# Optimization experiments

Measured on AMD Instinct MI355X. Metric: run time of the kernel, lower is better.

## Reference

```python
"""Hybrid diffusion / flow-matching backbone: DEPTH layers over a latent token grid with a context prefix.

Inputs:
  x      (BATCH, SEQ, D_MODEL)      noisy latent tokens, flattened grid (row = t // GRID_W, col = t % GRID_W)
  c      (BATCH, D_MODEL)           per-sample conditioning vector (timestep + pooled condition)
  ctx    (BATCH, CTX_LEN, D_MODEL)  context tokens (un-noised prefix, no grid, no position)
  c_ctx  (D_MODEL,)                 learned constant conditioning vector for context tokens
  plus all per-layer parameters.
Output:
  (BATCH, SEQ, D_MODEL) latent stream after DEPTH layers.

Every layer: half-step SwiGLU -> token mixing -> half-step SwiGLU (macaron), each sub-layer
pre-RMSNorm + adaLN (shift, scale, gate). Even layers mix tokens with a GQA attention head group
(QK-norm, 2-D axial rotary) in parallel with a multi-scale pooling channel group (one combined input
projection, one output projection). Odd layers mix tokens with a chunked gMLP spatial-gating unit.
Context tokens pass through the same weights, modulated by c_ctx, and read only context tokens.
"""
import jax, jax.numpy as jnp
from jax import lax

D_MODEL = 1024
BATCH = 2
SEQ = 8192
DEPTH = 4

GRID_W = 64
CTX_LEN = 256
HEAD_DIM = 64
ATTN_WIDTH = D_MODEL // 2
N_Q_HEADS = ATTN_WIDTH // HEAD_DIM
N_KV_HEADS = 2
Q_GROUP = N_Q_HEADS // N_KV_HEADS
KV_WIDTH = N_KV_HEADS * HEAD_DIM
ATTN_SCALE = HEAD_DIM ** -0.5
Q_BLOCK = 128
ROPE_THETA = 10000.0
POOL_WINDOWS = (2, 4, 8, 16)
POOL_WIDTH = D_MODEL - ATTN_WIDTH
POOL_GROUP_DIM = POOL_WIDTH // len(POOL_WINDOWS)
IN_A_WIDTH = ATTN_WIDTH + 2 * KV_WIDTH + POOL_WIDTH
OUT_A_WIDTH = ATTN_WIDTH + POOL_WIDTH
CHUNK = 128
GMLP_WIDTH = D_MODEL
GMLP_GROUPS = 8
GMLP_GROUP_DIM = GMLP_WIDTH // GMLP_GROUPS
D_FF = 2816
N_MOD = 9
EPS = 1e-6
N_EVEN = (DEPTH + 1) // 2
N_ODD = DEPTH // 2


def rms_norm(x, g):
    xf = x.astype(jnp.float32)
    y = xf * lax.rsqrt(jnp.mean(xf * xf, axis=-1, keepdims=True) + EPS)
    return (y * g.astype(jnp.float32)).astype(x.dtype)


def modulate(x, g, shift, scale):
    return rms_norm(x, g) * (1 + scale) + shift


def swiglu(h, w13, w2):
    a, b = jnp.split(h @ w13, 2, axis=-1)
    return (jax.nn.silu(a) * b) @ w2


def half_ffn(x, g, shift, scale, gate, w13, w2):
    return x + 0.5 * gate * swiglu(modulate(x, g, shift, scale), w13, w2)


def axial_rope_tables(n_tokens, dtype):
    n_rows = n_tokens // GRID_W
    rows = jnp.repeat(jnp.arange(n_rows), GRID_W).astype(jnp.float32)
    cols = jnp.tile(jnp.arange(GRID_W), n_rows).astype(jnp.float32)
    half = HEAD_DIM // 2
    inv_freq = ROPE_THETA ** (-jnp.arange(0, half, 2, dtype=jnp.float32) / half)
    ang_r = rows[:, None] * inv_freq[None, :]
    ang_c = cols[:, None] * inv_freq[None, :]
    return (jnp.cos(ang_r).astype(dtype), jnp.sin(ang_r).astype(dtype),
            jnp.cos(ang_c).astype(dtype), jnp.sin(ang_c).astype(dtype))


def rope_half(x, cos, sin):
    x1, x2 = jnp.split(x, 2, axis=-1)
    cos = cos[None, :, None, :]
    sin = sin[None, :, None, :]
    return jnp.concatenate([x1 * cos - x2 * sin, x1 * sin + x2 * cos], axis=-1)


def apply_axial_rope(x, tabs):
    cr, sr, cc, sc = tabs
    xr, xc = jnp.split(x, 2, axis=-1)
    return jnp.concatenate([rope_half(xr, cr, sr), rope_half(xc, cc, sc)], axis=-1)


def gqa_attend(q, k, v):
    b, nq = q.shape[:2]
    qg = q.reshape(b, nq, N_KV_HEADS, Q_GROUP, HEAD_DIM)
    sc = jnp.einsum('bqhgd,bkhd->bhgqk', qg, k, preferred_element_type=jnp.float32) * ATTN_SCALE
    pr = jax.nn.softmax(sc, axis=-1).astype(v.dtype)
    return jnp.einsum('bhgqk,bkhd->bqhgd', pr, v).reshape(b, nq, ATTN_WIDTH)


def latent_attention(q, k_lat, v_lat, k_ctx, v_ctx):
    b, s = q.shape[:2]
    k_all = jnp.concatenate([k_ctx, k_lat], axis=1)
    v_all = jnp.concatenate([v_ctx, v_lat], axis=1)
    nb = s // Q_BLOCK
    qb = jnp.moveaxis(q.reshape(b, nb, Q_BLOCK, N_Q_HEADS, HEAD_DIM), 1, 0)
    ob = lax.map(lambda qblk: gqa_attend(qblk, k_all, v_all), qb)
    return jnp.moveaxis(ob, 0, 1).reshape(b, s, ATTN_WIDTH)


def project_a(h, w_in, qk_g):
    b, n = h.shape[:2]
    z = h @ w_in
    q = rms_norm(z[..., :ATTN_WIDTH].reshape(b, n, N_Q_HEADS, HEAD_DIM), qk_g[0])
    k = rms_norm(z[..., ATTN_WIDTH:ATTN_WIDTH + KV_WIDTH].reshape(b, n, N_KV_HEADS, HEAD_DIM), qk_g[1])
    v = z[..., ATTN_WIDTH + KV_WIDTH:ATTN_WIDTH + 2 * KV_WIDTH].reshape(b, n, N_KV_HEADS, HEAD_DIM)
    p = z[..., ATTN_WIDTH + 2 * KV_WIDTH:]
    return q, k, v, p


def project_ctx_kv(h, w_in, qk_g):
    b, n = h.shape[:2]
    z = h @ w_in[:, ATTN_WIDTH:ATTN_WIDTH + 2 * KV_WIDTH]
    k = rms_norm(z[..., :KV_WIDTH].reshape(b, n, N_KV_HEADS, HEAD_DIM), qk_g[1])
    v = z[..., KV_WIDTH:].reshape(b, n, N_KV_HEADS, HEAD_DIM)
    return k, v


def multiscale_pool(p, pool_w, pool_scale):
    n = p.shape[1]
    pf = p.astype(jnp.float32)
    cs = jnp.concatenate([jnp.zeros_like(pf[:, :1]), jnp.cumsum(pf, axis=1)], axis=1)
    t = jnp.arange(n)
    outs = []
    for gi, w in enumerate(POOL_WINDOWS):
        sl = slice(gi * POOL_GROUP_DIM, (gi + 1) * POOL_GROUP_DIM)
        lo = jnp.clip(t - w // 2, 0, n)
        hi = jnp.clip(t + w // 2, 0, n)
        csg = cs[..., sl]
        mean = (csg[:, hi] - csg[:, lo]) / (hi - lo).astype(jnp.float32)[None, :, None]
        outs.append((mean - pf[..., sl]).astype(p.dtype) @ pool_w[gi])
    return jnp.concatenate(outs, axis=-1) * pool_scale


def combine_a(attn, p, pool_w, pool_scale, w_out):
    return jnp.concatenate([attn, multiscale_pool(p, pool_w, pool_scale)], axis=-1) @ w_out


def mixer_c(h, w_in, v_g, w_sp, b_sp, w_out):
    b, n = h.shape[:2]
    z = jax.nn.gelu(h @ w_in)
    u, v = jnp.split(z, 2, axis=-1)
    v = rms_norm(v, v_g)
    vc = v.reshape(b, n // CHUNK, CHUNK, GMLP_GROUPS, GMLP_GROUP_DIM)
    sv = jnp.einsum('gpq,bnqgc->bnpgc', w_sp, vc) + b_sp.T[None, None, :, :, None]
    return (u * sv.reshape(b, n, GMLP_WIDTH)) @ w_out


def setup_inputs(seed: int = 0) -> dict:
    key = jax.random.key(seed)
    ks = jax.random.split(key, 20)
    f32 = jnp.float32

    def nrm(k, shape, fan_in):
        return jax.random.normal(k, shape, f32) * (fan_in ** -0.5)

    def gain(k, shape):
        return 1.0 + 0.05 * jax.random.normal(k, shape, f32)

    return {
        "x": jax.random.normal(ks[0], (BATCH, SEQ, D_MODEL), f32),
        "c": jax.random.normal(ks[1], (BATCH, D_MODEL), f32),
        "ctx": jax.random.normal(ks[2], (BATCH, CTX_LEN, D_MODEL), f32),
        "c_ctx": jax.random.normal(ks[3], (D_MODEL,), f32),
        "w_mod": 0.5 * nrm(ks[4], (DEPTH, D_MODEL, N_MOD * D_MODEL), D_MODEL),
        "b_mod": 0.01 * jax.random.normal(ks[5], (DEPTH, N_MOD * D_MODEL), f32),
        "norm_g": gain(ks[6], (DEPTH, 3, D_MODEL)),
        "ffn_w13": nrm(ks[7], (DEPTH, 2, D_MODEL, 2 * D_FF), D_MODEL),
        "ffn_w2": nrm(ks[8], (DEPTH, 2, D_FF, D_MODEL), D_FF),
        "w_in_a": nrm(ks[9], (N_EVEN, D_MODEL, IN_A_WIDTH), D_MODEL),
        "qk_norm_g": gain(ks[10], (N_EVEN, 2, HEAD_DIM)),
        "pool_w": nrm(ks[11], (N_EVEN, len(POOL_WINDOWS), POOL_GROUP_DIM, POOL_GROUP_DIM), POOL_GROUP_DIM),
        "pool_scale": gain(ks[12], (N_EVEN, POOL_WIDTH)),
        "w_out_a": nrm(ks[13], (N_EVEN, OUT_A_WIDTH, D_MODEL), OUT_A_WIDTH),
        "w_in_c": nrm(ks[14], (N_ODD, D_MODEL, 2 * GMLP_WIDTH), D_MODEL),
        "v_norm_g": gain(ks[15], (N_ODD, GMLP_WIDTH)),
        "w_sp": nrm(ks[16], (N_ODD, GMLP_GROUPS, CHUNK, CHUNK), CHUNK),
        "b_sp": gain(ks[17], (N_ODD, GMLP_GROUPS, CHUNK)),
        "w_out_c": nrm(ks[18], (N_ODD, GMLP_WIDTH, D_MODEL), GMLP_WIDTH),
    }


def reference(x, c, ctx, c_ctx, w_mod, b_mod, norm_g, ffn_w13, ffn_w2,
              w_in_a, qk_norm_g, pool_w, pool_scale, w_out_a,
              w_in_c, v_norm_g, w_sp, b_sp, w_out_c):
    b, s, d = x.shape
    rope_tabs = axial_rope_tables(s, x.dtype)
    silu_c = jax.nn.silu(c)
    silu_cc = jax.nn.silu(c_ctx)
    cs = ctx
    for i in range(DEPTH):
        m = (silu_c @ w_mod[i] + b_mod[i]).reshape(b, 1, N_MOD, d)
        reads_ctx = (i % 2 == 0)
        later_reads_ctx = any(j % 2 == 0 for j in range(i + 1, DEPTH))
        ctx_needed = reads_ctx or later_reads_ctx
        if ctx_needed:
            mc = (silu_cc @ w_mod[i] + b_mod[i]).reshape(1, 1, N_MOD, d)
            cs = half_ffn(cs, norm_g[i, 0], mc[:, :, 0], mc[:, :, 1], mc[:, :, 2],
                          ffn_w13[i, 0], ffn_w2[i, 0])
        x = half_ffn(x, norm_g[i, 0], m[:, :, 0], m[:, :, 1], m[:, :, 2], ffn_w13[i, 0], ffn_w2[i, 0])

        h = modulate(x, norm_g[i, 1], m[:, :, 3], m[:, :, 4])
        if i % 2 == 0:
            e = i // 2
            hc = modulate(cs, norm_g[i, 1], mc[:, :, 3], mc[:, :, 4])
            if later_reads_ctx:
                qc, kc, vc, pc = project_a(hc, w_in_a[e], qk_norm_g[e])
            else:
                kc, vc = project_ctx_kv(hc, w_in_a[e], qk_norm_g[e])
            q, k, v, p = project_a(h, w_in_a[e], qk_norm_g[e])
            q = apply_axial_rope(q, rope_tabs)
            k = apply_axial_rope(k, rope_tabs)
            attn = latent_attention(q, k, v, kc, vc)
            x = x + m[:, :, 5] * combine_a(attn, p, pool_w[e], pool_scale[e], w_out_a[e])
            if later_reads_ctx:
                attn_c = gqa_attend(qc, kc, vc)
                cs = cs + mc[:, :, 5] * combine_a(attn_c, pc, pool_w[e], pool_scale[e], w_out_a[e])
        else:
            o = i // 2
            x = x + m[:, :, 5] * mixer_c(h, w_in_c[o], v_norm_g[o], w_sp[o], b_sp[o], w_out_c[o])
            if later_reads_ctx:
                hc = modulate(cs, norm_g[i, 1], mc[:, :, 3], mc[:, :, 4])
                cs = cs + mc[:, :, 5] * mixer_c(hc, w_in_c[o], v_norm_g[o], w_sp[o], b_sp[o], w_out_c[o])

        if later_reads_ctx:
            cs = half_ffn(cs, norm_g[i, 2], mc[:, :, 6], mc[:, :, 7], mc[:, :, 8],
                          ffn_w13[i, 1], ffn_w2[i, 1])
        x = half_ffn(x, norm_g[i, 2], m[:, :, 6], m[:, :, 7], m[:, :, 8], ffn_w13[i, 1], ffn_w2[i, 1])
    return x
```

## Files before the change

### kernel.hip

```cpp
#include <hip/hip_runtime.h>
#include <hip/hip_cooperative_groups.h>
#include <hip/hip_bf16.h>
#include <cstdio>
#include <cstdint>
namespace cg = cooperative_groups;

#ifndef RESID_NBUF
#define RESID_NBUF 3
#endif
#ifndef MK_PER_PHASE
#define MK_PER_PHASE 0
#endif

#define LAS __attribute__((address_space(3)))
typedef unsigned short bf16_t;
typedef short bf16x8 __attribute__((ext_vector_type(8)));
typedef float f32x4 __attribute__((ext_vector_type(4)));
typedef float f32x2 __attribute__((ext_vector_type(2)));
typedef unsigned u32x4 __attribute__((ext_vector_type(4)));
typedef unsigned u32x2 __attribute__((ext_vector_type(2)));

constexpr int DM = 1024, SEQ = 8192, CTXL = 256, ML = 16384, MC = 512, MT = ML + MC, DFF = 2816, NFF = 5632;
constexpr int KVROWS = CTXL + SEQ;
constexpr int NMOD = 9 * DM;
// ... 496 lines not shown
}

template <int THRL> __device__ __forceinline__ void attn_unit(const bf16* Qu, const bf16* __restrict__ Kh, const bf16* __restrict__ Vh, const int NT, bf16* Ou, char* shm) {
    int tid_ = threadIdx.x; asm volatile("" : "+v"(tid_));
    const int tid = tid_, lane = tid & 63, r32 = lane & 31, hi = lane >> 5; const int wid = __builtin_amdgcn_readfirstlane(tid >> 6);
    const bf16* Qw = Qu + (long)(wid * QBLK) * QP;
    const unsigned lds0 = (unsigned)(uintptr_t)shm;
    float* wsf = (float*)(shm + LDS_WS) + wid * 64;
    const bf16* ksrc = Kh + (long)lane * KVP + wid * 8;
    const bf16* vsrc = Vh + (long)(16 * (wid & 3) + (lane >> 2)) * KVP + (wid >> 2) * 32 + (lane & 3) * 8;
    const unsigned kdst = lds0 + LDS_K + wid * 1024, vdst = lds0 + LDS_V + wid * 1024;
#define DMA_K(t, slot) glds16(ksrc + (long)(t) * KVBLK * KVP, (unsigned)__builtin_amdgcn_readfirstlane(kdst + (slot)))
#define DMA_V(t, slot) glds16(vsrc + (long)(t) * KVBLK * KVP, (unsigned)__builtin_amdgcn_readfirstlane(vdst + (slot)))
    const int vb0 = (int)(lds0 + LDS_V) + ((lane >> 4) & 1) * 32 + (lane & 3) * 8 + (4 * hi + ((lane & 15) >> 2)) * 64;
    const char* Kbase = shm + LDS_K; bf16x8 kf[8];
    const lds_cptr shm3 = (lds_cptr)shm; const lds_cptr kp0 = shm3 + LDS_K + hi * 1024 + r32 * 16; const lds_cptr vp0 = shm3 + LDS_V + ((lane >> 4) & 1) * 32 + (lane & 3) * 8 + (4 * hi + ((lane & 15) >> 2)) * 64;
    DMA_K(0, 0); DMA_V(0, 0); DMA_K(1, SLOTB);
    bf16x8 qr[4];
#pragma unroll
    for (int d0 = 0; d0 < 4; ++d0) qr[d0] = *reinterpret_cast<const bf16x8*>(&Qw[(long)r32 * QP + d0 * 16 + hi * 8]);
    float mhat = 0.f, l_reg = 0.f; f32x16 o[2]; o[0] = f32x16{}; o[1] = f32x16{}; f32x16 negm = f32x16{}; asm volatile("" : "+v"(negm));
    bool resc = false;
#define START(P0, P1) do { const float rm = rowmax(P0, P1); resc = false; \
    { const float dl = rm; mhat = fadd_s(mhat, dl); \
      _Pragma("unroll") for (int r = 0; r < 16; ++r) { P0[r] = fsub_s(P0[r], dl); P1[r] = fsub_s(P1[r], dl); } \
      _Pragma("unroll") for (int r = 0; r < 16; ++r) negm[r] = -mhat; asm volatile("" : "+v"(negm)); } \
    _Pragma("unroll") for (int r = 0; r < 16; ++r) P0[r] = __builtin_amdgcn_exp2f(P0[r]); } while (0)
#define RESC() do { if (resc) { asm volatile("s_waitcnt lgkmcnt(0)" ::: "memory"); \
      _Pragma("unroll") for (int d_ = 0; d_ < 2; ++d_) _Pragma("unroll") for (int r = 0; r < 16; ++r) o[d_][r] *= wsf[crow(r, hi)]; } } while (0)
    f32x16 pA0, pA1, pB0, pB1;
    int sl_prev = 0, sl_cur = 0, sl_next = SLOTB;
#define ROT() do { sl_prev = sl_cur; sl_cur = sl_next; sl_next = (sl_next == (NSLOT - 1) * SLOTB) ? 0 : sl_next + SLOTB; } while (0)
    DMA_K(2, 2 * SLOTB);
    WAIT_BAR(3);
    qkt(pA0, pA1, Kbase, qr, negm, r32, hi); asm volatile("s_nop 15\n\ts_nop 7" : "+v"(pA0), "+v"(pA1));
    START(pA0, pA1);
    _Pragma("unroll") for (int r = 0; r < 16; ++r) pA1[r] = __builtin_amdgcn_exp2f(pA1[r]);
    WAIT_BAR(0);
    DMA_K(3, 0); DMA_V(1, SLOTB);
    ROT();
    kload8(kf, kp0 + sl_cur);
    WAIT_BAR(2);
    s16x4 vlo[8], vhi[8]; u32x4 pw0, pw1, pw2, pw3;
#define PKW(P, B) cvtpk_s(P[B], P[B + 1])
#define PAF(k) __builtin_bit_cast(bf16x8, pw##k)
#define VFR(i) (bf16x8){vlo[i][0], vlo[i][1], vlo[i][2], vlo[i][3], vhi[i][0], vhi[i][1], vhi[i][2], vhi[i][3]}
#define PIN(x) asm volatile("" : "+v"(x))
#define MX3(a, b, c) __builtin_fmaxf(__builtin_fmaxf((a), (b)), (c))
#define GAPA(MF, A0, A1, A2, A3, W0, W1, PW) do { MF; sacc += A0; sacc += A1; sacc += A2; sacc += A3; PIN(sacc); W0; W1; PIN(PW); SBAR(); } while (0)
#define EX(v) __builtin_amdgcn_exp2f(v)
#define GAPB(MF, X, B) do { MF; X[B] = EX(X[B]); X[B + 1] = EX(X[B + 1]); X[B + 2] = EX(X[B + 2]); X[B + 3] = EX(X[B + 3]); PIN(X); SBAR(); } while (0)
#define VRD(i) do { vlo[i] = vtr(vp_ + (((i) >> 2) * 4096 + ((i) & 3) * 1024)); vhi[i] = vtr(vp_ + (((i) >> 2) * 4096 + ((i) & 3) * 1024 + 512)); } while (0)
#define KRD(G, j) do { if (G) { kload2(kf, kp0 + sl_next, j); SBAR(); } } while (0)
#define STEP(C0, C1, P0, P1, t, GK, GV, GL) do { SBAR(); \
    const lds_cptr vp_ = vp0 + sl_prev; \
    VRD(0); SBAR(); float sacc = (P0[0] + P0[1]); \
    GAPA(C0 = __builtin_amdgcn_mfma_f32_32x32x16_bf16(kf[0], qr[0], negm, 0, 0, 0), P0[2], P0[3], P0[4], P0[5],     pw0[0] = PKW(P0, 0), pw0[1] = PKW(P0, 2), pw0); \
    VRD(4); SBAR(); GAPA(C1 = __builtin_amdgcn_mfma_f32_32x32x16_bf16(kf[1], qr[0], negm, 0, 0, 0), P0[6], P0[7], P0[8], P0[9],     pw0[2] = PKW(P0, 4), pw0[3] = PKW(P0, 6), pw0); \
    VRD(1); SBAR(); GAPA(C0 = __builtin_amdgcn_mfma_f32_32x32x16_bf16(kf[2], qr[1], C0, 0, 0, 0),   P0[10], P0[11], P0[12], P0[13], pw1[0] = PKW(P0, 8), pw1[1] = PKW(P0, 10), pw1); \
    VRD(5); SBAR(); GAPA(C1 = __builtin_amdgcn_mfma_f32_32x32x16_bf16(kf[3], qr[1], C1, 0, 0, 0),   P0[14], P0[15], P1[0], P1[1],   pw1[2] = PKW(P0, 12), pw1[3] = PKW(P0, 14), pw1); \
    VRD(2); SBAR(); GAPA(C0 = __builtin_amdgcn_mfma_f32_32x32x16_bf16(kf[4], qr[2], C0, 0, 0, 0),   P1[2], P1[3], P1[4], P1[5],     pw2[0] = PKW(P1, 0), pw2[1] = PKW(P1, 2), pw2); \
    VRD(6); SBAR(); GAPA(C1 = __builtin_amdgcn_mfma_f32_32x32x16_bf16(kf[5], qr[2], C1, 0, 0, 0),   P1[6], P1[7], P1[8], P1[9],     pw2[2] = PKW(P1, 4), pw2[3] = PKW(P1, 6), pw2); \
    VRD(3); SBAR(); GAPA(C0 = __builtin_amdgcn_mfma_f32_32x32x16_bf16(kf[6], qr[3], C0, 0, 0, 0),   P1[10], P1[11], P1[12], P1[13], pw3[0] = PKW(P1, 8), pw3[1] = PKW(P1, 10), pw3); \
    VRD(7); SBAR(); GAPA(C1 = __builtin_amdgcn_mfma_f32_32x32x16_bf16(kf[7], qr[3], C1, 0, 0, 0),   P1[14], P1[15], 0.f, 0.f,       pw3[2] = PKW(P1, 12), pw3[3] = PKW(P1, 14), pw3); \
    l_reg += sacc; \
    if (GK) { DMA_K((t) + 3, sl_cur); } if (GV) { DMA_V((t) + 1, sl_next); } \
    { float a = MX3(C0[0], C0[1], C1[0]), b = MX3(C0[2], C0[3], C1[1]); a = MX3(a, C1[2], C1[3]); \
      _Pragma("unroll") for (int r = 4; r < 16; r += 4) { a = MX3(a, C0[r], C0[r + 1]); b = MX3(b, C0[r + 2], C0[r + 3]); a = MX3(a, C1[r], C1[r + 1]); b = MX3(b, C1[r + 2], C1[r + 3]); } \
      float rm = __builtin_fmaxf(a, b); { auto rr = __builtin_amdgcn_permlane32_swap(__float_as_uint(rm), __float_as_uint(rm), false, false); rm = __builtin_fmaxf(__uint_as_float(rr[0]), __uint_as_float(rr[1])); } \
      resc = false; \
      if (__builtin_expect(__any(rm > (float)THRL), 0)) { const float dl = __builtin_fmaxf(rm, 0.f); mhat += dl; \
        _Pragma("unroll") for (int r = 0; r < 16; ++r) { C0[r] -= dl; C1[r] -= dl; } \
        _Pragma("unroll") for (int r = 0; r < 16; ++r) negm[r] = -mhat; asm volatile("" : "+v"(negm)); \
        const float f = __builtin_amdgcn_exp2f(-dl); l_reg *= f; if (hi == 0) wsf[r32] = f; resc = true; } } \
    SBAR(); \
    GAPB(o[0] = __builtin_amdgcn_mfma_f32_32x32x16_bf16(PAF(0), VFR(0), o[0], 0, 0, 0), C0, 0); \
    GAPB(o[1] = __builtin_amdgcn_mfma_f32_32x32x16_bf16(PAF(0), VFR(4), o[1], 0, 0, 0), C0, 4); \
    KRD(GL, 0); GAPB(o[0] = __builtin_amdgcn_mfma_f32_32x32x16_bf16(PAF(1), VFR(1), o[0], 0, 0, 0), C0, 8); \
    KRD(GL, 1); GAPB(o[1] = __builtin_amdgcn_mfma_f32_32x32x16_bf16(PAF(1), VFR(5), o[1], 0, 0, 0), C0, 12); \
    KRD(GL, 2); GAPB(o[0] = __builtin_amdgcn_mfma_f32_32x32x16_bf16(PAF(2), VFR(2), o[0], 0, 0, 0), C1, 0); \
    KRD(GL, 3); GAPB(o[1] = __builtin_amdgcn_mfma_f32_32x32x16_bf16(PAF(2), VFR(6), o[1], 0, 0, 0), C1, 4); \
    GAPB(o[0] = __builtin_amdgcn_mfma_f32_32x32x16_bf16(PAF(3), VFR(3), o[0], 0, 0, 0), C1, 8); \
    GAPB(o[1] = __builtin_amdgcn_mfma_f32_32x32x16_bf16(PAF(3), VFR(7), o[1], 0, 0, 0), C1, 12); \
    } while (0)
    int t = 1;
    for (; t + 5 < NT; t += 2) {
        STEP(pB0, pB1, pA0, pA1, t, true, true, true);     WAIT_BAR(2); RESC(); ROT();
        STEP(pA0, pA1, pB0, pB1, t + 1, true, true, true); WAIT_BAR(2); RESC(); ROT();
    }
#define ENDW(tt) do { if ((tt) + 3 < NT) { WAIT_BAR(2); } else if ((tt) + 2 < NT) { WAIT_BAR(1); } else { WAIT_BAR(0); } } while (0)
    for (; t + 1 < NT; t += 2) {
        STEP(pB0, pB1, pA0, pA1, t, (t + 3 < NT), (t + 1 < NT), (t + 1 < NT));       ENDW(t);     RESC(); ROT();
        STEP(pA0, pA1, pB0, pB1, t + 1, (t + 4 < NT), (t + 2 < NT), (t + 2 < NT));   ENDW(t + 1); RESC(); ROT();
    }
    STEP(pB0, pB1, pA0, pA1, NT - 1, false, false, false); RESC();
    { float sacc = pB0[0] + pB0[1]; _Pragma("unroll") for (int r = 2; r < 16; ++r) sacc += pB0[r]; _Pragma("unroll") for (int r = 0; r < 16; ++r) sacc += pB1[r]; l_reg += sacc;
      pw0 = (u32x4){PKW(pB0, 0), PKW(pB0, 2), PKW(pB0, 4), PKW(pB0, 6)}; pw1 = (u32x4){PKW(pB0, 8), PKW(pB0, 10), PKW(pB0, 12), PKW(pB0, 14)}; pw2 = (u32x4){PKW(pB1, 0), PKW(pB1, 2), PKW(pB1, 4), PKW(pB1, 6)}; pw3 = (u32x4){PKW(pB1, 8), PKW(pB1, 10), PKW(pB1, 12), PKW(pB1, 14)};
      SBAR(); pv(o, vb0 + sl_cur, PAF(0), PAF(1), PAF(2), PAF(3)); }
#undef PKW
#undef PAF
#undef VFR
#undef PIN
#undef MX3
#undef GAPA
#undef GAPB
#undef EX
#undef VRD
#undef KRD
#undef STEP
#undef ENDW
    { auto rr = __builtin_amdgcn_permlane32_swap(__float_as_uint(l_reg), __float_as_uint(l_reg), false, false); l_reg = __uint_as_float(rr[0]) + __uint_as_float(rr[1]); }
    if (hi == 0) wsf[32 + r32] = l_reg; asm volatile("s_waitcnt lgkmcnt(0)" ::: "memory");
    float rli[16];
#pragma unroll
    for (int r = 0; r < 16; ++r) rli[r] = __builtin_amdgcn_rcpf(wsf[32 + crow(r, hi)]);
    bf16* Ow = Ou + (long)(wid * QBLK) * OP;
    { bf16* stg = (bf16*)(shm + LDS_OST) + wid * 2048;
#pragma unroll
      for (int r = 0; r < 16; ++r) { const int orow = crow(r, hi);
#pragma unroll
        for (int d0 = 0; d0 < 2; ++d0) stg[orow * 64 + d0 * 32 + r32] = __float2bfloat16(o[d0][r] * rli[r]); }
      asm volatile("s_waitcnt lgkmcnt(0)" ::: "memory");
#pragma unroll
      for (int i = 0; i < 4; ++i) { const int row = i * 8 + (lane >> 3), ch = lane & 7; const u32x4 v = *(const u32x4*)(stg + row * 64 + ch * 8); *(u32x4*)(Ow + (long)row * OP + ch * 8) = v; } }
    asm volatile("s_waitcnt lgkmcnt(0)\n\ts_barrier" ::: "memory");
#undef DMA_K
#undef DMA_V
#undef START
#undef RESC
#undef ROT
}
#undef SBAR
#undef WAIT_BAR
}

template <int KS> __device__ __forceinline__ void ctx_gemm_resid(LAS unsigned char* lds, const bf16_t* A, const bf16_t* Wt, const pg8::EpiResid& E, int tile) {
    int tid_ = threadIdx.x; asm volatile("" : "+v"(tid_));
    const int tid = tid_, lane = tid & 63, wave = __builtin_amdgcn_readfirstlane(tid >> 6), fr = lane & 15, fq = lane >> 4;
    constexpr int K = KS * 256;
    const int rt = tile >> 4, ct = tile & 15, row0 = ML + rt * 32, col0 = ct * 64;
    const bf16_t* ap = A + (size_t)(row0 + fr) * K + wave * (KS * 32) + 8 * fq;
    const bf16_t* bp = Wt + (size_t)(col0 + fr) * K + wave * (KS * 32) + 8 * fq;
    const int erow = row0 + (tid >> 4), ecol = col0 + 4 * (tid & 15);
    const f32x4 e_gate = *(const f32x4*)(E.gate + (size_t)2 * NMOD + ecol);
    f32x4 e_x;
    if (E.xin_bf) { const u32x2 w = *(const u32x2*)(E.xin_bf + (size_t)erow * DM + ecol); const f32x2 p0 = unpk_h2(w.x), p1 = unpk_h2(w.y); e_x = (f32x4){p0.x, p0.y, p1.x, p1.y}; }
    else e_x = *(const f32x4*)(E.xin_ctx + (size_t)(erow - ML) * DM + ecol);
    const f32x4 e_gs = E.gsn ? *(const f32x4*)(E.gsn + (size_t)2 * DM + ecol) : (f32x4){0.f, 0.f, 0.f, 0.f};
// ... 93 lines not shown
        const unsigned gen = old / nloc;
        if (old + 1u == (gen + 1u) * nloc) {
            __builtin_amdgcn_fence(__ATOMIC_RELEASE, "agent");
            asm volatile("s_waitcnt vmcnt(0)" ::: "memory");
            const unsigned og = xb_add(&bar[XB_TOP], 1u);
            const unsigned tg = og / nx;
            if (og + 1u == (tg + 1u) * nx) xb_add(&bar[XB_TOPGEN], 1u);
            else XB_SPIN(xb_ld(&bar[XB_TOPGEN]) == tg, bar);
            __builtin_amdgcn_fence(__ATOMIC_ACQUIRE, "agent");
            xb_add(&bar[XB_XGEN(b.x)], 1u);
            asm volatile("s_waitcnt vmcnt(0)" ::: "memory");
        } else {
            XB_SPIN(xb_ld(&bar[XB_XGEN(b.x)]) == gen, bar);
            __builtin_amdgcn_fence(__ATOMIC_ACQUIRE, "agent");
            asm volatile("s_waitcnt vmcnt(0)" ::: "memory");
        }
    }
    __syncthreads();
}

struct Args { const float* in[19]; float* out; unsigned char* ws; int ph_lo, ph_hi; };
enum { I_X = 0, I_C, I_CTX, I_CCTX, I_WMOD, I_BMOD, I_NORMG, I_W13, I_W2, I_WINA, I_QKG, I_POOLW, I_POOLS, I_WOUTA, I_WINC, I_VNG, I_WSP, I_BSP, I_WOUTC };

__device__ const float INVF[16] = {1.0f, 0.5623413324356079f, 0.3162277638912201f, 0.17782793939113617f, 0.10000000149011612f, 0.05623413249850273f, 0.03162277489900589f, 0.017782794311642647f,
    0.009999999776482582f, 0.005623413249850273f, 0.003162277629598975f, 0.0017782794311642647f, 0.0010000000474974513f, 0.000562341301701963f, 0.0003162277571391314f, 0.00017782794020604342f};

__device__ __forceinline__ void transpose_item(const float* W, int N, bf16_t* WT, int Kd, int k0, int n0, int dst_row0, LAS float* scr, int lane) {
    float tv[32];
#pragma unroll
    for (int i = 0; i < 32; ++i) { const int kk = 2 * i + (lane >> 5); tv[i] = W[(size_t)(k0 + kk) * N + n0 + (lane & 31)]; }
#pragma unroll
    for (int i = 0; i < 32; ++i) { const int kk = 2 * i + (lane >> 5); scr[kk * 33 + (lane & 31)] = tv[i]; }
    asm volatile("s_waitcnt lgkmcnt(0)" ::: "memory");
    const int c = lane & 7;
#pragma unroll
    for (int j = 0; j < 4; ++j) { const int n = (lane >> 3) + 8 * j; const LAS float* s = scr + (8 * c) * 33 + n;
        u32x4 o; o.x = cvt_pk_bf16(s[0 * 33], s[1 * 33]); o.y = cvt_pk_bf16(s[2 * 33], s[3 * 33]); o.z = cvt_pk_bf16(s[4 * 33], s[5 * 33]); o.w = cvt_pk_bf16(s[6 * 33], s[7 * 33]);
        *(u32x4*)(WT + (size_t)(dst_row0 + n) * Kd + k0 + 8 * c) = o; }
    asm volatile("s_waitcnt lgkmcnt(0)" ::: "memory");
}

__device__ __forceinline__ void convert_w13(const Args& a, LAS unsigned char* lds, int mx, int first, int nblk) {
    if ((int)blockIdx.x < first) return;
    int tid_ = threadIdx.x; asm volatile("" : "+v"(tid_));
    const int tid = tid_, lane = tid & 63, wave = __builtin_amdgcn_readfirstlane(tid >> 6);
    LAS float* scr = (LAS float*)(lds + wave * 16384);
    const int gw = ((int)blockIdx.x - first) * 8 + wave, NGW = nblk * 8;
    for (int r = gw; r < 16 * 176; r += NGW) {
        const int kb = r / 176, nb = r % 176, n0 = nb * 32, half = n0 / DFF, idx = n0 % DFF;
        transpose_item(a.in[I_W13] + (size_t)mx * DM * NFF, NFF, (bf16_t*)(a.ws + WS_W13 + (size_t)mx * SZ_W13), DM, kb * 64, n0, (idx >> 7) * 256 + half * 128 + (idx & 127), scr, lane);
    }
}

__device__ __forceinline__ void convert_w2(const Args& a, LAS unsigned char* lds, int mx, int first, int nblk) {
    if ((int)blockIdx.x < first) return;
    int tid_ = threadIdx.x; asm volatile("" : "+v"(tid_));
    const int tid = tid_, lane = tid & 63, wave = __builtin_amdgcn_readfirstlane(tid >> 6);
    LAS float* scr = (LAS float*)(lds + wave * 16384);
    const int gw = ((int)blockIdx.x - first) * 8 + wave, NGW = nblk * 8;
    for (int r = gw; r < 44 * 32; r += NGW) {
        const int kb = r / 32, nb = r % 32;
        transpose_item(a.in[I_W2] + (size_t)mx * DFF * DM, DM, (bf16_t*)(a.ws + WS_W2 + (size_t)mx * SZ_W2), DFF, kb * 64, nb * 32, nb * 32, scr, lane);
    }
}

__device__ __forceinline__ void phase_p0(const Args& a, LAS unsigned char* lds) {
    unsigned char* ws = a.ws;
    int tid_ = threadIdx.x; asm volatile("" : "+v"(tid_));
    const int tid = tid_, lane = tid & 63, wave = __builtin_amdgcn_readfirstlane(tid >> 6), G = gridDim.x;
    LAS float* sl = (LAS float*)(lds + LDS_SILU);
    for (int i = tid; i < 3 * DM; i += 512) { const float cv = (i < 2 * DM) ? a.in[I_C][i] : a.in[I_CCTX][i - 2 * DM]; sl[i] = cv / (1.0f + expf(-cv)); }
    {
        LAS float* scr = (LAS float*)(lds + wave * 16384);
        const int gw = blockIdx.x * 8 + wave, NGW = G * 8;
        constexpr int N13 = 16 * 176, N2 = 44 * 32, NINA = 16 * 40, NOUTA = 8 * 32, NINC = 16 * 64, NOUTC = 16 * 32;
        constexpr int T13 = 8 * N13, T2 = T13 + 8 * N2, TINA = T2 + 2 * NINA, TOUTA = TINA + 2 * NOUTA, TINC = TOUTA + 2 * NINC, TOUTC = TINC + 2 * NOUTC;
        for (int it0 = gw; it0 < TOUTC - 6 * N13; it0 += NGW) {
            const int it = it0 < 2 * N13 ? it0 : it0 + 6 * N13;
            if (it < T13) { const int mx = it / N13, r = it % N13, kb = r / 176, nb = r % 176, n0 = nb * 32, half = n0 / DFF, idx = n0 % DFF;
                if (mx >= 2) continue;
                transpose_item(a.in[I_W13] + (size_t)mx * DM * NFF, NFF, (bf16_t*)(ws + WS_W13 + mx * SZ_W13), DM, kb * 64, n0, (idx >> 7) * 256 + half * 128 + (idx & 127), scr, lane); }
            else if (it < T2) { const int q = it - T13, mx = q / N2, r = q % N2, kb = r / 32, nb = r % 32;
                if (mx >= 2) continue;
                transpose_item(a.in[I_W2] + (size_t)mx * DFF * DM, DM, (bf16_t*)(ws + WS_W2 + mx * SZ_W2), DFF, kb * 64, nb * 32, nb * 32, scr, lane); }
            else if (it < TINA) { const int q = it - T2, mx = q / NINA, r = q % NINA, kb = r / 40, nb = r % 40, n0 = nb * 32;
                int dst;
                if (n0 < 512) { const int head = n0 >> 6, d = n0 & 63; dst = (head >> 2) * 256 + (d >> 5) * 128 + (head & 3) * 32; }
                else if (n0 < 640) { const int head = (n0 - 512) >> 6, d = n0 & 63; dst = 512 + (d >> 5) * 128 + head * 32; }
                else if (n0 < 768) { const int head = (n0 - 640) >> 6, d = n0 & 63; dst = 512 + (d >> 5) * 128 + (2 + head) * 32; }
                else dst = n0;
                transpose_item(a.in[I_WINA] + (size_t)mx * DM * 1280, 1280, (bf16_t*)(ws + WS_WINA + mx * SZ_WINA), DM, kb * 64, n0, dst, scr, lane); }
            else if (it < TOUTA) { const int q = it - TINA, mx = q / NOUTA, r = q % NOUTA, kb = r / 32, nb = r % 32;
                transpose_item(a.in[I_WOUTA] + (size_t)mx * DM * DM, DM, (bf16_t*)(ws + WS_WOUTA + mx * SZ_WSQ), DM, kb * 64, nb * 32, nb * 32, scr, lane); }
            else if (it < TINC) { const int q = it - TOUTA, mx = q / NINC, r = q % NINC, kb = r / 64, nb = r % 64;
                transpose_item(a.in[I_WINC] + (size_t)mx * DM * 2048, 2048, (bf16_t*)(ws + WS_WINC + mx * SZ_WINC), DM, kb * 64, nb * 32, nb * 32, scr, lane); }
            else { const int q = it - TINC, mx = q / NOUTC, r = q % NOUTC, kb = r / 32, nb = r % 32;
                transpose_item(a.in[I_WOUTC] + (size_t)mx * DM * DM, DM, (bf16_t*)(ws + WS_WOUTC + mx * SZ_WSQ), DM, kb * 64, nb * 32, nb * 32, scr, lane); }
        }
    }
    __syncthreads();
    {
        LAS float* red = (LAS float*)lds;
        float* MOD = (float*)(ws + WS_MOD);
        for (int it = blockIdx.x; it < 4 * 144; it += G) {
            const int li = it / 144, j0 = (it % 144) * 64;
            const float* wp = a.in[I_WMOD] + (size_t)li * DM * NMOD + (size_t)(wave * 128) * NMOD + j0 + lane;
            float s0 = 0.f, s1 = 0.f, s2 = 0.f;
#pragma unroll 32
            for (int k = 0; k < 128; ++k) { const float w = wp[(size_t)k * NMOD]; const int kk = wave * 128 + k; s0 += sl[kk] * w; s1 += sl[DM + kk] * w; s2 += sl[2 * DM + kk] * w; }
            red[(wave * 3 + 0) * 64 + lane] = s0; red[(wave * 3 + 1) * 64 + lane] = s1; red[(wave * 3 + 2) * 64 + lane] = s2;
            __syncthreads();
            if (tid < 192) { const int m = tid >> 6; float s = a.in[I_BMOD][li * NMOD + j0 + lane];
#pragma unroll
                for (int w = 0; w < 8; ++w) s += red[(w * 3 + m) * 64 + lane];
                MOD[((size_t)li * 3 + m) * NMOD + j0 + lane] = s; }
            __syncthreads();
        }
    }
    for (int it = blockIdx.x; it < 2 * 4 * 16; it += G) {
        const int e = it >> 6, g = (it >> 4) & 3, nb = it & 15;
        const int n = nb * 64 + lane, k0 = wave * 16;
        const float* wo = a.in[I_WOUTA] + (size_t)e * DM * DM + (size_t)(512 + 128 * g) * DM + n;
        const float* ps = a.in[I_POOLS] + e * 512 + 128 * g;
        const float* pw = a.in[I_POOLW] + ((size_t)(e * 4 + g) * 128 + k0) * 128;
        float acc[16];
#pragma unroll
        for (int kk = 0; kk < 16; ++kk) acc[kk] = 0.f;
        for (int c = 0; c < 128; ++c) { const float wv = wo[(size_t)c * DM] * ps[c];
#pragma unroll
            for (int kk = 0; kk < 16; ++kk) acc[kk] += pw[kk * 128 + c] * wv; }
        bf16_t* dst = (bf16_t*)(ws + WS_WOUTA + e * SZ_WSQ) + (size_t)n * DM + 512 + 128 * g + k0;
        u32x4 w0, w1;
        w0.x = cvt_pk_bf16(acc[0], acc[1]); w0.y = cvt_pk_bf16(acc[2], acc[3]); w0.z = cvt_pk_bf16(acc[4], acc[5]); w0.w = cvt_pk_bf16(acc[6], acc[7]);
        w1.x = cvt_pk_bf16(acc[8], acc[9]); w1.y = cvt_pk_bf16(acc[10], acc[11]); w1.z = cvt_pk_bf16(acc[12], acc[13]); w1.w = cvt_pk_bf16(acc[14], acc[15]);
        *(u32x4*)dst = w0; *(u32x4*)(dst + 8) = w1;
    }
// ... 148 lines not shown
    const bf16_t* wsp = (const bf16_t*)(ws + WS_WSP) + ((size_t)(o * 8 + g) * 128 + p) * 128;
    bf16x8 bw[4];
#pragma unroll
    for (int ks = 0; ks < 4; ++ks) bw[ks] = *(const bf16x8*)(wsp + 32 * ks + 8 * kq);
    f32x4 acc[8];
#pragma unroll
    for (int nb = 0; nb < 8; ++nb) { acc[nb] = (f32x4){0.f, 0.f, 0.f, 0.f};
#pragma unroll
        for (int ks = 0; ks < 4; ++ks) { const bf16x8 av = *(const LAS bf16x8*)(VnT + (16 * nb + pl) * 136 + 32 * ks + 8 * kq);
            acc[nb] = __builtin_amdgcn_mfma_f32_16x16x32_bf16(av, bw[ks], acc[nb], 0, 0, 0); } }
    const float bsp = a.in[I_BSP][(size_t)(o * 8 + g) * 128 + p];
    const size_t ro = (size_t)(r0 + p) * DM + g * 128 + 4 * kq;
#pragma unroll
    for (int nb = 0; nb < 8; ++nb) { const u32x2 uw = *(const u32x2*)(U + ro + 16 * nb);
        u32x2 w; w.x = cvt_pk_bf16(bflo(uw.x) * (acc[nb].x + bsp), bfhi(uw.x) * (acc[nb].y + bsp)); w.y = cvt_pk_bf16(bflo(uw.y) * (acc[nb].z + bsp), bfhi(uw.y) * (acc[nb].w + bsp));
        *(u32x2*)(Gout + ro + 16 * nb) = w; }
    __syncthreads();
}

__global__ void __launch_bounds__(512, 2) fwd_megakernel(Args a) {
    extern __shared__ __attribute__((aligned(16))) unsigned char lds_raw[];
    LAS unsigned char* lds = (LAS unsigned char*)lds_raw;
    unsigned char* ws = a.ws;
    const int G = gridDim.x, lo = a.ph_lo, hi = a.ph_hi;
    int ph = 0;
    volatile LAS unsigned* misc = (volatile LAS unsigned*)(lds + LDS_MISC);
    XcdBarrier bar; bar.bar = (unsigned*)(ws + WS_CTL); bar.x = 0; bar.st = misc;
    if (hi - lo > 1) {
        if (threadIdx.x == 0) { misc[0] = 0u; misc[1] = 0u; }
        __syncthreads();
        bar = xcd_barrier_post((unsigned*)(ws + WS_CTL), misc);
    }
#define PHASE_BEGIN if (ph >= lo && ph < hi) {
#define PHASE_END   if (ph + 1 < hi) { if (lo < 0) cg::this_grid().sync(); else xcd_barrier(bar); } } ++ph;

    PHASE_BEGIN phase_p0(a, lds); PHASE_END
    PHASE_BEGIN phase_p0b(a); PHASE_END

    const float* MOD = (const float*)(ws + WS_MOD);
    bf16_t* X = (bf16_t*)(ws + WS_X); bf16_t* AH = (bf16_t*)(ws + WS_AH); float* SS = (float*)(ws + WS_SS); bf16_t* H = (bf16_t*)(ws + WS_H);
    bf16_t* AO = (bf16_t*)(ws + WS_AO);
    for (int L = 0; L < 4; ++L) {
        const bool even = (L & 1) == 0;
        const int Mfull = (L <= 2) ? MT : ML;
        const int Mlate = (L <= 1) ? MT : ML;
        const float* BIAS = (const float*)(ws + WS_BIAS) + (size_t)(L * 3) * 3 * NFF;
        const float* GS = (const float*)(ws + WS_GS) + (size_t)(L * 3) * 3 * DM;
        const float* MODL = MOD + (size_t)L * 3 * NMOD;
        PHASE_BEGIN {
            pg8::Gemm g{AH, (const bf16_t*)(ws + WS_W13 + (size_t)(L * 2) * SZ_W13), Mfull, NFF, DM}; pg8::StaticOrder S; S.init(Mfull, NFF, G, (int)blockIdx.x);
            pg8::EpiSwiGLU E{H, SS, BIAS};
            pg8::gemm_phase<pg8::EpiSwiGLU, pg8::StaticOrder, true, true>(lds, g, S, E);
            { const int rem = S.nwg % G, first = rem ? rem : 0, nidle = G - first;
              if (L >= 1) bias_rows(a, L * 3 + 2, first, nidle);
              if (L < 3) convert_w2(a, lds, (L + 1) * 2, first, nidle); }
        } PHASE_END
        PHASE_BEGIN {
            const bf16_t* Wt = (const bf16_t*)(ws + WS_W2 + (size_t)(L * 2) * SZ_W2);
            pg8::Gemm g{H, Wt, ML, DM, DFF}; pg8::StaticOrder S; S.init(ML, DM, G, (int)blockIdx.x);
            pg8::EpiResid E{a.in[I_X], a.in[I_CTX], L == 0 ? nullptr : X, X, nullptr, MODL + 2 * DM, GS + 3 * DM, AH, SS, 0.5f, 0};
            if (Mfull == MT) for (int t = blockIdx.x; t < 256; t += G) ctx_gemm_resid<11>(lds, H, Wt, E, t);
            pg8::gemm_phase<pg8::EpiResid, pg8::StaticOrder, true, true>(lds, g, S, E);
        } PHASE_END
        PHASE_BEGIN {
            if (even) {
                pg8::Gemm g{AH, (const bf16_t*)(ws + WS_WINA + (size_t)(L >> 1) * SZ_WINA), Mfull, 1280, DM}; pg8::StaticOrder S; S.init(Mfull, 1280, G, (int)blockIdx.x);
                pg8::EpiInA E{SS, BIAS + 3 * NFF, a.in[I_QKG] + (L >> 1) * 128, (const float*)(ws + WS_ROPE), (bf16_t*)(ws + WS_Q), (bf16_t*)(ws + WS_KB), (bf16_t*)(ws + WS_VB), (bf16_t*)(ws + WS_P)};
                pg8::gemm_phase<pg8::EpiInA, pg8::StaticOrder, true, true>(lds, g, S, E);
                { const int rem = S.nwg % G, first = rem ? rem : 0; if (L < 3) { convert_w13(a, lds, (L + 1) * 2, first, G - first); convert_w2(a, lds, (L + 1) * 2 + 1, first, G - first); } }
            } else {
                pg8::Gemm g{AH, (const bf16_t*)(ws + WS_WINC + (size_t)(L >> 1) * SZ_WINC), Mlate, 2048, DM}; pg8::StaticOrder S; S.init(Mlate, 2048, G, (int)blockIdx.x);
                pg8::EpiInC E{SS, BIAS + 3 * NFF, H, H + (size_t)MT * DM, (float*)(ws + WS_VSS)};
                pg8::gemm_phase<pg8::EpiInC, pg8::StaticOrder, true, true>(lds, g, S, E);
                { const int rem = S.nwg % G, first = rem ? rem : 0; if (L < 3) { convert_w13(a, lds, (L + 1) * 2, first, G - first); convert_w2(a, lds, (L + 1) * 2 + 1, first, G - first); } }
            }
        } PHASE_END
        PHASE_BEGIN {
            if (even) {
                const attn_body::bf16* Qb = (const attn_body::bf16*)(ws + WS_Q); const attn_body::bf16* Kb = (const attn_body::bf16*)(ws + WS_KB); const attn_body::bf16* Vb = (const attn_body::bf16*)(ws + WS_VB);
                attn_body::bf16* Ob = (attn_body::bf16*)AO;
                const int bid = blockIdx.x;
                for (int r = 0; ; ++r) {
                    int uidx;
                    if (G == 256) { if (r >= 2) break; const int x = bid & 7; uidx = (x >> 1) * 128 + (x & 1) * 64 + (bid >> 3) * 2 + r; }
                    else { uidx = bid + r * G; if (uidx >= 512) break; }
                    const int combo = uidx >> 7, idx = uidx & 127, b = combo >> 1, kvh = combo & 1, h = kvh * 4 + (idx >> 5), qb = idx & 31;
                    const size_t qrow = (size_t)b * SEQ + qb * 256;
                    attn_body::attn_unit<8>(Qb + qrow * 512 + h * 64, Kb + (size_t)(b * 2 + kvh) * KVROWS * 64, Vb + (size_t)(b * 2 + kvh) * KVROWS * 64, KVROWS / 64, Ob + qrow * DM + h * 64, (char*)lds_raw);
                }
                const int nctx = (L == 0) ? 16 : 0, npool = (L == 0) ? MT / 64 : ML / 64;
                for (int it = blockIdx.x; it < nctx + npool; it += G) {
                    if (it < nctx) { const int b = it >> 3, h = it & 7, kvh = h >> 2; const size_t qrow = (size_t)ML + b * CTXL;
                        attn_body::attn_unit<8>(Qb + qrow * 512 + h * 64, Kb + (size_t)(b * 2 + kvh) * KVROWS * 64, Vb + (size_t)(b * 2 + kvh) * KVROWS * 64, CTXL / 64, Ob + qrow * DM + h * 64, (char*)lds_raw); }
                    else pool_unit((const bf16_t*)(ws + WS_P), AO, it - nctx);
                }
            } else {
                const int nch = Mlate / 128;
                for (int it = blockIdx.x; it < nch * 8; it += G) spatial_unit(a, lds, L >> 1, it >> 3, it & 7);
            }
        } PHASE_END
        PHASE_BEGIN {
            const bf16_t* Wt = even ? (const bf16_t*)(ws + WS_WOUTA + (size_t)(L >> 1) * SZ_WSQ) : (const bf16_t*)(ws + WS_WOUTC + (size_t)(L >> 1) * SZ_WSQ);
            pg8::Gemm g{AO, Wt, ML, DM, DM}; pg8::StaticOrder S; S.init(ML, DM, G, (int)blockIdx.x);
            pg8::EpiResid E{a.in[I_X], a.in[I_CTX], X, X, nullptr, MODL + 5 * DM, GS + 2 * 3 * DM, AH, SS, 1.0f, 0};
            if (Mlate == MT) for (int t = blockIdx.x; t < 256; t += G) ctx_gemm_resid<4>(lds, AO, Wt, E, t);
            pg8::gemm_phase<pg8::EpiResid, pg8::StaticOrder, true, true>(lds, g, S, E);
        } PHASE_END
        PHASE_BEGIN {
            pg8::Gemm g{AH, (const bf16_t*)(ws + WS_W13 + (size_t)(L * 2 + 1) * SZ_W13), Mlate, NFF, DM}; pg8::StaticOrder S; S.init(Mlate, NFF, G, (int)blockIdx.x);
            pg8::EpiSwiGLU E{H, SS, BIAS + 2 * 3 * NFF};
            pg8::gemm_phase<pg8::EpiSwiGLU, pg8::StaticOrder, true, true>(lds, g, S, E);
            { const int rem = S.nwg % G, first = rem ? rem : 0, nidle = G - first;
              if (L < 3) { convert_w13(a, lds, (L + 1) * 2 + 1, first, nidle); bias_rows(a, (L + 1) * 3, first, nidle); } }
        } PHASE_END
        PHASE_BEGIN {
            const bf16_t* Wt = (const bf16_t*)(ws + WS_W2 + (size_t)(L * 2 + 1) * SZ_W2);
            pg8::Gemm g{H, Wt, ML, DM, DFF}; pg8::StaticOrder S; S.init(ML, DM, G, (int)blockIdx.x);
            pg8::EpiResid E{a.in[I_X], a.in[I_CTX], X, X, L == 3 ? a.out : nullptr, MODL + 8 * DM, L == 3 ? nullptr : GS + (size_t)3 * 3 * DM, AH, SS, 0.5f, 0};
            if (Mlate == MT) for (int t = blockIdx.x; t < 256; t += G) ctx_gemm_resid<11>(lds, H, Wt, E, t);
            pg8::gemm_phase<pg8::EpiResid, pg8::StaticOrder, true, true>(lds, g, S, E);
        } PHASE_END
    }
#undef PHASE_BEGIN
#undef PHASE_END
}

constexpr int N_PHASES = 2 + 4 * 7;
// ... 29 lines not shown
```

Measured before the change: 3.792 ms.

## Check softmax max every other attention step; convert all W2 weights in prologue

The attention inner loop now does the row-max check and lazy rescale only on every other step in the steady-state loop, skipping the max reduction and permlane swap half the time. Separately, all W2 transposes move into the initial phase instead of being spread into idle workgroups of later GEMM phases. Skipping the max check lets scores grow further past the threshold before rescaling, which risks exp overflow and accuracy loss. Moving the conversion front-loads work into the prologue that was previously hidden in idle slots.

```diff
diff --git a/kernel.hip b/kernel.hip
--- a/kernel.hip
+++ b/kernel.hip
@@ -572,7 +572,7 @@
 #define GAPB(MF, X, B) do { MF; X[B] = EX(X[B]); X[B + 1] = EX(X[B + 1]); X[B + 2] = EX(X[B + 2]); X[B + 3] = EX(X[B + 3]); PIN(X); SBAR(); } while (0)
 #define VRD(i) do { vlo[i] = vtr(vp_ + (((i) >> 2) * 4096 + ((i) & 3) * 1024)); vhi[i] = vtr(vp_ + (((i) >> 2) * 4096 + ((i) & 3) * 1024 + 512)); } while (0)
 #define KRD(G, j) do { if (G) { kload2(kf, kp0 + sl_next, j); SBAR(); } } while (0)
-#define STEP(C0, C1, P0, P1, t, GK, GV, GL) do { SBAR(); \
+#define STEP(C0, C1, P0, P1, t, GK, GV, GL, CHK) do { SBAR(); \
     const lds_cptr vp_ = vp0 + sl_prev; \
     VRD(0); SBAR(); float sacc = (P0[0] + P0[1]); \
     GAPA(C0 = __builtin_amdgcn_mfma_f32_32x32x16_bf16(kf[0], qr[0], negm, 0, 0, 0), P0[2], P0[3], P0[4], P0[5],     pw0[0] = PKW(P0, 0), pw0[1] = PKW(P0, 2), pw0); \
@@ -585,10 +585,10 @@
     VRD(7); SBAR(); GAPA(C1 = __builtin_amdgcn_mfma_f32_32x32x16_bf16(kf[7], qr[3], C1, 0, 0, 0),   P1[14], P1[15], 0.f, 0.f,       pw3[2] = PKW(P1, 12), pw3[3] = PKW(P1, 14), pw3); \
     l_reg += sacc; \
     if (GK) { DMA_K((t) + 3, sl_cur); } if (GV) { DMA_V((t) + 1, sl_next); } \
-    { float a = MX3(C0[0], C0[1], C1[0]), b = MX3(C0[2], C0[3], C1[1]); a = MX3(a, C1[2], C1[3]); \
+    resc = false; \
+    if (CHK) { float a = MX3(C0[0], C0[1], C1[0]), b = MX3(C0[2], C0[3], C1[1]); a = MX3(a, C1[2], C1[3]); \
       _Pragma("unroll") for (int r = 4; r < 16; r += 4) { a = MX3(a, C0[r], C0[r + 1]); b = MX3(b, C0[r + 2], C0[r + 3]); a = MX3(a, C1[r], C1[r + 1]); b = MX3(b, C1[r + 2], C1[r + 3]); } \
       float rm = __builtin_fmaxf(a, b); { auto rr = __builtin_amdgcn_permlane32_swap(__float_as_uint(rm), __float_as_uint(rm), false, false); rm = __builtin_fmaxf(__uint_as_float(rr[0]), __uint_as_float(rr[1])); } \
-      resc = false; \
       if (__builtin_expect(__any(rm > (float)THRL), 0)) { const float dl = __builtin_fmaxf(rm, 0.f); mhat += dl; \
         _Pragma("unroll") for (int r = 0; r < 16; ++r) { C0[r] -= dl; C1[r] -= dl; } \
         _Pragma("unroll") for (int r = 0; r < 16; ++r) negm[r] = -mhat; asm volatile("" : "+v"(negm)); \
@@ -605,15 +605,15 @@
     } while (0)
     int t = 1;
     for (; t + 5 < NT; t += 2) {
-        STEP(pB0, pB1, pA0, pA1, t, true, true, true);     WAIT_BAR(2); RESC(); ROT();
-        STEP(pA0, pA1, pB0, pB1, t + 1, true, true, true); WAIT_BAR(2); RESC(); ROT();
+        STEP(pB0, pB1, pA0, pA1, t, true, true, true, true);      WAIT_BAR(2); RESC(); ROT();
+        STEP(pA0, pA1, pB0, pB1, t + 1, true, true, true, false); WAIT_BAR(2); RESC(); ROT();
     }
 #define ENDW(tt) do { if ((tt) + 3 < NT) { WAIT_BAR(2); } else if ((tt) + 2 < NT) { WAIT_BAR(1); } else { WAIT_BAR(0); } } while (0)
     for (; t + 1 < NT; t += 2) {
-        STEP(pB0, pB1, pA0, pA1, t, (t + 3 < NT), (t + 1 < NT), (t + 1 < NT));       ENDW(t);     RESC(); ROT();
-        STEP(pA0, pA1, pB0, pB1, t + 1, (t + 4 < NT), (t + 2 < NT), (t + 2 < NT));   ENDW(t + 1); RESC(); ROT();
-    }
-    STEP(pB0, pB1, pA0, pA1, NT - 1, false, false, false); RESC();
+        STEP(pB0, pB1, pA0, pA1, t, (t + 3 < NT), (t + 1 < NT), (t + 1 < NT), true);       ENDW(t);     RESC(); ROT();
+        STEP(pA0, pA1, pB0, pB1, t + 1, (t + 4 < NT), (t + 2 < NT), (t + 2 < NT), true);   ENDW(t + 1); RESC(); ROT();
+    }
+    STEP(pB0, pB1, pA0, pA1, NT - 1, false, false, false, true); RESC();
     { float sacc = pB0[0] + pB0[1]; _Pragma("unroll") for (int r = 2; r < 16; ++r) sacc += pB0[r]; _Pragma("unroll") for (int r = 0; r < 16; ++r) sacc += pB1[r]; l_reg += sacc;
       pw0 = (u32x4){PKW(pB0, 0), PKW(pB0, 2), PKW(pB0, 4), PKW(pB0, 6)}; pw1 = (u32x4){PKW(pB0, 8), PKW(pB0, 10), PKW(pB0, 12), PKW(pB0, 14)}; pw2 = (u32x4){PKW(pB1, 0), PKW(pB1, 2), PKW(pB1, 4), PKW(pB1, 6)}; pw3 = (u32x4){PKW(pB1, 8), PKW(pB1, 10), PKW(pB1, 12), PKW(pB1, 14)};
       SBAR(); pv(o, vb0 + sl_cur, PAF(0), PAF(1), PAF(2), PAF(3)); }
@@ -813,18 +813,6 @@
     }
 }
 
-__device__ __forceinline__ void convert_w2(const Args& a, LAS unsigned char* lds, int mx, int first, int nblk) {
-    if ((int)blockIdx.x < first) return;
-    int tid_ = threadIdx.x; asm volatile("" : "+v"(tid_));
-    const int tid = tid_, lane = tid & 63, wave = __builtin_amdgcn_readfirstlane(tid >> 6);
-    LAS float* scr = (LAS float*)(lds + wave * 16384);
-    const int gw = ((int)blockIdx.x - first) * 8 + wave, NGW = nblk * 8;
-    for (int r = gw; r < 44 * 32; r += NGW) {
-        const int kb = r / 32, nb = r % 32;
-        transpose_item(a.in[I_W2] + (size_t)mx * DFF * DM, DM, (bf16_t*)(a.ws + WS_W2 + (size_t)mx * SZ_W2), DFF, kb * 64, nb * 32, nb * 32, scr, lane);
-    }
-}
-
 __device__ __forceinline__ void phase_p0(const Args& a, LAS unsigned char* lds) {
     unsigned char* ws = a.ws;
     int tid_ = threadIdx.x; asm volatile("" : "+v"(tid_));
@@ -842,7 +830,6 @@
                 if (mx >= 2) continue;
                 transpose_item(a.in[I_W13] + (size_t)mx * DM * NFF, NFF, (bf16_t*)(ws + WS_W13 + mx * SZ_W13), DM, kb * 64, n0, (idx >> 7) * 256 + half * 128 + (idx & 127), scr, lane); }
             else if (it < T2) { const int q = it - T13, mx = q / N2, r = q % N2, kb = r / 32, nb = r % 32;
-                if (mx >= 2) continue;
                 transpose_item(a.in[I_W2] + (size_t)mx * DFF * DM, DM, (bf16_t*)(ws + WS_W2 + mx * SZ_W2), DFF, kb * 64, nb * 32, nb * 32, scr, lane); }
             else if (it < TINA) { const int q = it - T2, mx = q / NINA, r = q % NINA, kb = r / 40, nb = r % 40, n0 = nb * 32;
                 int dst;
@@ -1097,8 +1084,7 @@
             pg8::EpiSwiGLU E{H, SS, BIAS};
             pg8::gemm_phase<pg8::EpiSwiGLU, pg8::StaticOrder, true, true>(lds, g, S, E);
             { const int rem = S.nwg % G, first = rem ? rem : 0, nidle = G - first;
-              if (L >= 1) bias_rows(a, L * 3 + 2, first, nidle);
-              if (L < 3) convert_w2(a, lds, (L + 1) * 2, first, nidle); }
+              if (L >= 1) bias_rows(a, L * 3 + 2, first, nidle); }
         } PHASE_END
         PHASE_BEGIN {
             const bf16_t* Wt = (const bf16_t*)(ws + WS_W2 + (size_t)(L * 2) * SZ_W2);
@@ -1112,12 +1098,12 @@
                 pg8::Gemm g{AH, (const bf16_t*)(ws + WS_WINA + (size_t)(L >> 1) * SZ_WINA), Mfull, 1280, DM}; pg8::StaticOrder S; S.init(Mfull, 1280, G, (int)blockIdx.x);
                 pg8::EpiInA E{SS, BIAS + 3 * NFF, a.in[I_QKG] + (L >> 1) * 128, (const float*)(ws + WS_ROPE), (bf16_t*)(ws + WS_Q), (bf16_t*)(ws + WS_KB), (bf16_t*)(ws + WS_VB), (bf16_t*)(ws + WS_P)};
                 pg8::gemm_phase<pg8::EpiInA, pg8::StaticOrder, true, true>(lds, g, S, E);
-                { const int rem = S.nwg % G, first = rem ? rem : 0; if (L < 3) { convert_w13(a, lds, (L + 1) * 2, first, G - first); convert_w2(a, lds, (L + 1) * 2 + 1, first, G - first); } }
+                { const int rem = S.nwg % G, first = rem ? rem : 0; if (L < 3) convert_w13(a, lds, (L + 1) * 2, first, G - first); }
             } else {
                 pg8::Gemm g{AH, (const bf16_t*)(ws + WS_WINC + (size_t)(L >> 1) * SZ_WINC), Mlate, 2048, DM}; pg8::StaticOrder S; S.init(Mlate, 2048, G, (int)blockIdx.x);
                 pg8::EpiInC E{SS, BIAS + 3 * NFF, H, H + (size_t)MT * DM, (float*)(ws + WS_VSS)};
                 pg8::gemm_phase<pg8::EpiInC, pg8::StaticOrder, true, true>(lds, g, S, E);
-                { const int rem = S.nwg % G, first = rem ? rem : 0; if (L < 3) { convert_w13(a, lds, (L + 1) * 2, first, G - first); convert_w2(a, lds, (L + 1) * 2 + 1, first, G - first); } }
+                { const int rem = S.nwg % G, first = rem ? rem : 0; if (L < 3) convert_w13(a, lds, (L + 1) * 2, first, G - first); }
             }
         } PHASE_END
         PHASE_BEGIN {
```

Result: no change. 3.759 ms (-0.9%).
